# Kernel optimization log

Hardware: AMD Instinct MI355X
Metric: run time of the kernel (lower is better)

Reference implementation:

```python
"""One layer of a hybrid bidirectional encoder trunk (Hymba-style parallel head groups), applied with shared weights to two request batches.

Layer (pre-RMSNorm, plain residual adds):
  h = x + 1/2 * SwiGLU_1(RMSNorm(x))                       # macaron first half-step FFN
  u = RMSNorm(h); [qA,kA,vA,qB,kB,vB] = u @ w_in            # one combined input projection
  oA = dilated sliding-window attention (LongNet mixture of dilations), partial rotary
  oB = 2-D neighbourhood attention over the 64-wide token grid, learned 2-D relative bias
  h = h + concat(RMSNorm(oA), RMSNorm(oB)) @ w_out          # one output projection
  h = h + 1/2 * SwiGLU_2(RMSNorm(h))                       # macaron second half-step FFN
y = RMSNorm_final(h)

Inputs:  x_prompt (BATCH, SEQ, D_MODEL), x_sample (DEC_BATCH, DEC_SEQ, D_MODEL), weights with a leading DEPTH axis.
Outputs: (y_prompt (BATCH, SEQ, D_MODEL), y_sample (DEC_BATCH, DEC_SEQ, D_MODEL)).
"""
import jax, jax.numpy as jnp
from jax import lax

D_MODEL = 4096
BATCH = 2
SEQ = 8192
DEPTH = 1
DEC_BATCH = 2
DEC_SEQ = 4096

HEAD_DIM = 128
N_HEADS_A = 16
N_HEADS_B = 16
WIDTH_A = N_HEADS_A * HEAD_DIM
WIDTH_B = N_HEADS_B * HEAD_DIM
MIX_WIDTH = WIDTH_A + WIDTH_B
D_FF = 11008
DILATED_CONFIGS = ((128, 1), (512, 4), (2048, 16))
BLK = 128
ROPE_THETA = 500000.0
ROT_DIM = HEAD_DIM // 4
GRID_W = 64
WIN_ROWS = 8
WIN_COLS = 16
NORM_EPS = 1e-6
NEG_INF = -1e30


def _rmsnorm(x, g):
    xf = x.astype(jnp.float32)
    y = xf * lax.rsqrt(jnp.mean(xf * xf, axis=-1, keepdims=True) + NORM_EPS)
    return (y * g.astype(jnp.float32)).astype(x.dtype)


def _swiglu(x, w_gate, w_up, w_down):
    return (jax.nn.silu(x @ w_gate) * (x @ w_up)) @ w_down


def _rope_partial(x):
    T = x.shape[1]
    pos = jnp.arange(T, dtype=jnp.float32)
    inv = ROPE_THETA ** (-jnp.arange(0, ROT_DIM, 2, dtype=jnp.float32) / ROT_DIM)
    ang = pos[:, None] * inv[None, :]
    cos = jnp.cos(ang)[None, :, None, :]
    sin = jnp.sin(ang)[None, :, None, :]
    xf = x.astype(jnp.float32)
    x1 = xf[..., :ROT_DIM // 2]
    x2 = xf[..., ROT_DIM // 2:ROT_DIM]
    out = jnp.concatenate([x1 * cos - x2 * sin, x2 * cos + x1 * sin, xf[..., ROT_DIM:]], axis=-1)
    return out.astype(x.dtype)


def _window_partials(q, k, v, half):
    """Centred sliding-window attention |i - j| <= half over axis 2.
    q, k, v: (B, G, L, H, dh). Returns normalised output (B,G,L,H,dh) f32,
    row max m (B,G,L,H) and softmax denominator den (B,G,L,H)."""
    B, G, L, H, dh = q.shape
    Lp = ((L + BLK - 1) // BLK) * BLK
    nb = Lp // BLK
    qb = jnp.pad(q, ((0, 0), (0, 0), (0, Lp - L), (0, 0), (0, 0))).reshape(B, G, nb, BLK, H, dh)
    pad = ((0, 0), (0, 0), (BLK, Lp - L + BLK), (0, 0), (0, 0))
    kp = jnp.pad(k, pad).reshape(B, G, nb + 2, BLK, H, dh)
    vp = jnp.pad(v, pad).reshape(B, G, nb + 2, BLK, H, dh)
    kn = jnp.concatenate([kp[:, :, :-2], kp[:, :, 1:-1], kp[:, :, 2:]], axis=3)
    vn = jnp.concatenate([vp[:, :, :-2], vp[:, :, 1:-1], vp[:, :, 2:]], axis=3)
    blk = jnp.arange(nb)[:, None] * BLK
    qpos = blk + jnp.arange(BLK)[None, :]
    kpos = blk - BLK + jnp.arange(3 * BLK)[None, :]
    valid_k = (kpos >= 0) & (kpos < L)
    mask = (jnp.abs(qpos[:, :, None] - kpos[:, None, :]) <= half) & valid_k[:, None, :]
    s = jnp.einsum('bgnqhd,bgnkhd->bgnhqk', qb, kn).astype(jnp.float32) * (HEAD_DIM ** -0.5)
    s = jnp.where(mask[None, None, :, None], s, NEG_INF)
    m = jnp.max(s, axis=-1)
    p = jnp.exp(s - m[..., None])
    den = jnp.sum(p, axis=-1)
    o = jnp.einsum('bgnhqk,bgnkhd->bgnqhd', p.astype(v.dtype), vn).astype(jnp.float32)
    o = o / jnp.swapaxes(den, -1, -2)[..., None]
    o = o.reshape(B, G, Lp, H, dh)[:, :, :L]
    m = jnp.swapaxes(m, -1, -2).reshape(B, G, Lp, H)[:, :, :L]
    den = jnp.swapaxes(den, -1, -2).reshape(B, G, Lp, H)[:, :, :L]
    return o, m, den


def _dilated_attention(q, k, v):
    """LongNet mixture of dilations, bidirectional. q,k,v: (B,T,H,dh) -> (B,T,H,dh)."""
    B, T, H, dh = q.shape
    outs, ms, dens = [], [], []
    for window, dil in DILATED_CONFIGS:
        half = window // (2 * dil)
        L = T // dil

        def strided(x):
            return x.reshape(B, L, dil, H, dh).transpose(0, 2, 1, 3, 4)

        o, m, den = _window_partials(strided(q), strided(k), strided(v), half)
        outs.append(o.transpose(0, 2, 1, 3, 4).reshape(B, T, H, dh))
        ms.append(m.transpose(0, 2, 1, 3).reshape(B, T, H))
        dens.append(den.transpose(0, 2, 1, 3).reshape(B, T, H))
    m_all = jnp.stack(ms)
    den_all = jnp.stack(dens)
    o_all = jnp.stack(outs)
    w = den_all * jnp.exp(m_all - jnp.max(m_all, axis=0, keepdims=True))
    o = jnp.sum(w[..., None] * o_all, axis=0) / jnp.sum(w, axis=0)[..., None]
    return o.astype(q.dtype)


def _neighbourhood_attention(q, k, v, rel_bias):
    """2-D neighbourhood attention on the (ROWS, GRID_W) grid.
    q,k,v: (B,T,H,dh); rel_bias: (H, 2*WIN_ROWS-1, 2*WIN_COLS-1)."""
    B, T, H, dh = q.shape
    rows = T // GRID_W
    wr = min(WIN_ROWS, rows)
    r = jnp.arange(rows)
    rs = jnp.clip(r - wr // 2, 0, rows - wr)
    row_idx = rs[:, None] + jnp.arange(wr)[None, :]
    c = jnp.arange(GRID_W)
    cs = jnp.clip(c - WIN_COLS // 2, 0, GRID_W - WIN_COLS)
    col_mask = (c[None, :] >= cs[:, None]) & (c[None, :] < cs[:, None] + WIN_COLS)
    qg = q.reshape(B, rows, GRID_W, H, dh)
    kr = k.reshape(B, rows, GRID_W, H, dh)[:, row_idx]
    vr = v.reshape(B, rows, GRID_W, H, dh)[:, row_idx]
    s = jnp.einsum('brqhd,brjkhd->brhqjk', qg, kr).astype(jnp.float32) * (HEAD_DIM ** -0.5)
    dr = row_idx - r[:, None] + (WIN_ROWS - 1)
    dc = jnp.clip(c[None, :] - c[:, None], -(WIN_COLS - 1), WIN_COLS - 1) + (WIN_COLS - 1)
    b = rel_bias.astype(jnp.float32)[:, dr]
    b = b[:, :, :, dc].transpose(1, 0, 3, 2, 4)
    s = s + b[None]
    s = jnp.where(col_mask[None, None, None, :, None, :], s, NEG_INF)
    p = jax.nn.softmax(s.reshape(B, rows, H, GRID_W, wr * GRID_W), axis=-1)
    p = p.reshape(B, rows, H, GRID_W, wr, GRID_W).astype(v.dtype)
    o = jnp.einsum('brhqjk,brjkhd->brqhd', p, vr)
    return o.reshape(B, T, H, dh)


def _layer(h, ffn1_norm, ffn1_w_gate, ffn1_w_up, ffn1_w_down, mix_norm, w_in, nbr_rel_bias,
           out_norm_a, out_norm_b, w_out, ffn2_norm, ffn2_w_gate, ffn2_w_up, ffn2_w_down):
    B, T, _ = h.shape
    h = h + 0.5 * _swiglu(_rmsnorm(h, ffn1_norm), ffn1_w_gate, ffn1_w_up, ffn1_w_down)
    u = _rmsnorm(h, mix_norm)
    qkv = u @ w_in
    splits = [WIDTH_A, 2 * WIDTH_A, 3 * WIDTH_A, 3 * WIDTH_A + WIDTH_B, 3 * WIDTH_A + 2 * WIDTH_B]
    qa, ka, va, qb, kb, vb = jnp.split(qkv, splits, axis=-1)
    heads_a = lambda t: t.reshape(B, T, N_HEADS_A, HEAD_DIM)
    heads_b = lambda t: t.reshape(B, T, N_HEADS_B, HEAD_DIM)
    qa, ka, va = _rope_partial(heads_a(qa)), _rope_partial(heads_a(ka)), heads_a(va)
    oa = _dilated_attention(qa, ka, va).reshape(B, T, WIDTH_A)
    ob = _neighbourhood_attention(heads_b(qb), heads_b(kb), heads_b(vb), nbr_rel_bias).reshape(B, T, WIDTH_B)
    merged = jnp.concatenate([_rmsnorm(oa, out_norm_a), _rmsnorm(ob, out_norm_b)], axis=-1)
    h = h + merged @ w_out
    h = h + 0.5 * _swiglu(_rmsnorm(h, ffn2_norm), ffn2_w_gate, ffn2_w_up, ffn2_w_down)
    return h


def setup_inputs(seed: int = 0) -> dict:
    key = jax.random.key(seed)
    ks = jax.random.split(key, 20)
    f32 = jnp.float32

    def normal(k, shape, scale):
        return jax.random.normal(k, shape, f32) * scale

    def gain(k, width):
        return 1.0 + 0.01 * jax.random.normal(k, (DEPTH, width), f32)

    return {
        "x_prompt": jax.random.normal(ks[0], (BATCH, SEQ, D_MODEL), f32),
        "x_sample": jax.random.normal(ks[1], (DEC_BATCH, DEC_SEQ, D_MODEL), f32),
        "ffn1_norm": gain(ks[2], D_MODEL),
        "ffn1_w_gate": normal(ks[3], (DEPTH, D_MODEL, D_FF), D_MODEL ** -0.5),
        "ffn1_w_up": normal(ks[4], (DEPTH, D_MODEL, D_FF), D_MODEL ** -0.5),
        "ffn1_w_down": normal(ks[5], (DEPTH, D_FF, D_MODEL), D_FF ** -0.5),
        "mix_norm": gain(ks[6], D_MODEL),
        "w_in": normal(ks[7], (DEPTH, D_MODEL, 3 * MIX_WIDTH), D_MODEL ** -0.5),
        "nbr_rel_bias": normal(ks[8], (DEPTH, N_HEADS_B, 2 * WIN_ROWS - 1, 2 * WIN_COLS - 1), 0.1),
        "out_norm_a": gain(ks[9], WIDTH_A),
        "out_norm_b": gain(ks[10], WIDTH_B),
        "w_out": normal(ks[11], (DEPTH, MIX_WIDTH, D_MODEL), MIX_WIDTH ** -0.5),
        "ffn2_norm": gain(ks[12], D_MODEL),
        "ffn2_w_gate": normal(ks[13], (DEPTH, D_MODEL, D_FF), D_MODEL ** -0.5),
        "ffn2_w_up": normal(ks[14], (DEPTH, D_MODEL, D_FF), D_MODEL ** -0.5),
        "ffn2_w_down": normal(ks[15], (DEPTH, D_FF, D_MODEL), D_FF ** -0.5),
        "final_norm": 1.0 + 0.01 * jax.random.normal(ks[16], (D_MODEL,), f32),
    }


def reference(x_prompt, x_sample, ffn1_norm, ffn1_w_gate, ffn1_w_up, ffn1_w_down, mix_norm, w_in,
              nbr_rel_bias, out_norm_a, out_norm_b, w_out, ffn2_norm, ffn2_w_gate, ffn2_w_up,
              ffn2_w_down, final_norm):
    def run(x):
        h = x
        for layer in range(DEPTH):
            h = _layer(h, ffn1_norm[layer], ffn1_w_gate[layer], ffn1_w_up[layer], ffn1_w_down[layer],
                       mix_norm[layer], w_in[layer], nbr_rel_bias[layer], out_norm_a[layer],
                       out_norm_b[layer], w_out[layer], ffn2_norm[layer], ffn2_w_gate[layer],
                       ffn2_w_up[layer], ffn2_w_down[layer])
        return _rmsnorm(h, final_norm)

    y_prompt = run(x_prompt)
    y_sample = run(x_sample)
    return (y_prompt, y_sample)
```

## Files before the change

### kernel.hip

```cpp
#include <hip/hip_runtime.h>
#include <cstdio>
#include <cstdint>

namespace pg8 {
#define PG8_LAS __attribute__((address_space(3)))
typedef unsigned short bf16_t;
typedef short bf16x8 __attribute__((ext_vector_type(8)));
typedef float f32x4 __attribute__((ext_vector_type(4)));
typedef unsigned u32x4 __attribute__((ext_vector_type(4)));
constexpr int BM = 256, BK = 64, HALF = 128, HTB = HALF * BK * 2  , STAGE_BYTES = 8 * HTB, NXCD = 8, WGM = 8;

__host__ __device__ __forceinline__ int lds_byte(int r, int c) { const int st = (r >> 4) * 2 + (c >> 5), rr = r & 15, cc = c & 31, ob = rr * 64 + cc * 2; return st * 1024 + (ob ^ (((ob >> 9) & 1) << 5)); }
__host__ __device__ __forceinline__ void stage_rc(int b, int& R, int& C) { const int st = b / 1024, sb = b % 1024, swz = sb ^ (((sb >> 9) & 1) << 5); R = (st >> 1) * 16 + swz / 64; C = (st & 1) * 32 + (swz % 64) / 2; }
__host__ __device__ __forceinline__ int perm32(int rho) { const int n = rho >> 4, i = rho & 15; return 8 * (i >> 2) + 4 * n + (i & 3); }

struct Unit { int pm, pn; };
struct Gemm { const bf16_t* A; const bf16_t* Bt; int M, N, K; };

struct StaticOrder {
    int nM, nN, nwg, G, c;
    __host__ __device__ void init(int M, int N, int G_, int c_) { nM = M / BM; nN = N / BM; nwg = nM * nN; G = G_; c = c_; }
    __host__ __device__ bool next(int i, Unit& u) const {
        const long L = (long)i * G + c; if (L >= nwg) return false;
        int wgid = (int)L; { const int q = nwg / NXCD, r = nwg % NXCD, xcd = wgid % NXCD, off = wgid / NXCD; wgid = (xcd < r ? xcd * (q + 1) : r * (q + 1) + (xcd - r) * q) + off; }
        const int nig = WGM * nN, gid = wgid / nig, fm = gid * WGM, gsz = (nM - fm) < WGM ? (nM - fm) : WGM;
        u.pm = fm + ((wgid % nig) % gsz); u.pn = (wgid % nig) / gsz; return true;
    }
    __device__ __forceinline__ void a_ready(const Unit&) const {}
    __device__ __forceinline__ void done(const Unit&) const {}
};

__device__ __forceinline__ unsigned cvt_pk_bf16(float lo, float hi) { unsigned r; asm volatile("v_cvt_pk_bf16_f32 %0, %1, %2" : "=v"(r) : "v"(lo), "v"(hi)); return r; }

struct EpiSwiGLU {
    static constexpr bool PERM = true, AFTER_DRAIN = false;
    bf16_t* O; int ldc;
    __device__ __forceinline__ void operator()(const f32x4 (&acc)[2][2][4][2], const Unit& u, int wr, int wc, int fr, int fq) const {
        const int row0 = u.pm * BM + wr * 64 + fr, col0 = u.pn * HALF + wc * 32 + 8 * fq;
#pragma unroll
        for (int ai = 0; ai < 2; ++ai)
#pragma unroll
            for (int m = 0; m < 4; ++m) { bf16_t* rowp = O + (size_t)(row0 + ai * HALF + m * 16) * ldc + col0;
                float hv[8];
#pragma unroll
                for (int n = 0; n < 2; ++n)
#pragma unroll
                    for (int i = 0; i < 4; ++i) { const float g = acc[ai][0][m][n][i], up = acc[ai][1][m][n][i];
                        const float e = __builtin_amdgcn_exp2f(g * -1.4426950408889634f); hv[4 * n + i] = g * __builtin_amdgcn_rcpf(1.0f + e) * up; }
                u32x4 w; w.x = cvt_pk_bf16(hv[0], hv[1]); w.y = cvt_pk_bf16(hv[2], hv[3]); w.z = cvt_pk_bf16(hv[4], hv[5]); w.w = cvt_pk_bf16(hv[6], hv[7]);
                *(u32x4*)rowp = w; }
    }
};
struct EpiRes {
    static constexpr bool PERM = false, AFTER_DRAIN = false;
    const float* base0; const float* base1; int split; float* out; int ldc; float alpha;
    __device__ __forceinline__ void operator()(const f32x4 (&acc)[2][2][4][2], const Unit& u, int wr, int wc, int fr, int fq) const {
        const int col0 = u.pn * BM + wc * 32 + 4 * fq; const int r0 = u.pm * BM;
        const float* bb = (r0 < split) ? base0 + (size_t)r0 * ldc : base1 + (size_t)(r0 - split) * ldc;
        float* ob = out + (size_t)r0 * ldc;
#pragma unroll
        for (int ai = 0; ai < 2; ++ai)
#pragma unroll
            for (int m = 0; m < 4; ++m) { const size_t off = (size_t)(ai * HALF + wr * 64 + m * 16 + fr) * ldc + col0;
#pragma unroll
                for (int bj = 0; bj < 2; ++bj)
#pragma unroll
                    for (int n = 0; n < 2; ++n) { const f32x4 bs = *(const f32x4*)(bb + off + bj * HALF + n * 16); *(f32x4*)(ob + off + bj * HALF + n * 16) = bs + acc[ai][bj][m][n] * alpha; }
                if (m & 1) asm volatile("" ::: "memory"); }
    }
};
struct EpiQKV {
    static constexpr bool PERM = true, AFTER_DRAIN = false;
    bf16_t* O; int ldc; const float* rope;
    __device__ __forceinline__ void operator()(f32x4 (&acc)[2][2][4][2], const Unit& u, int wr, int wc, int fr, int fq) const {
        const int row0 = u.pm * BM + wr * 64 + fr, col0 = u.pn * BM + wc * 32 + 8 * fq;
        if (u.pn < 16 && wc == 0) {
            const float sgn = (fq < 2) ? -1.f : 1.f;
#pragma unroll
            for (int ai = 0; ai < 2; ++ai)
#pragma unroll
                for (int m = 0; m < 4; ++m) { const int row = row0 + ai * HALF + m * 16; const int pos = (row < 16384) ? (row & 8191) : (row & 4095);
                    const f32x4* tb = (const f32x4*)(rope + (size_t)pos * 32 + 16 * (fq & 1));
                    const f32x4 t0 = tb[0], t1 = tb[1], t2 = tb[2], t3 = tb[3];
                    const float cs[8] = {t0[0], t0[2], t1[0], t1[2], t2[0], t2[2], t3[0], t3[2]}, sn[8] = {t0[1], t0[3], t1[1], t1[3], t2[1], t2[3], t3[1], t3[3]};
#pragma unroll
                    for (int bj = 0; bj < 2; ++bj)
#pragma unroll
                        for (int n = 0; n < 2; ++n)
#pragma unroll
                            for (int i = 0; i < 4; ++i) { const float v = acc[ai][bj][m][n][i]; const float pv = __shfl_xor(v, 32); acc[ai][bj][m][n][i] = v * cs[4 * n + i] + sgn * pv * sn[4 * n + i]; } }
        }
#pragma unroll
        for (int ai = 0; ai < 2; ++ai)
#pragma unroll
            for (int m = 0; m < 4; ++m) { bf16_t* rowp = O + (size_t)(row0 + ai * HALF + m * 16) * ldc + col0;
#pragma unroll
                for (int bj = 0; bj < 2; ++bj) { const f32x4 v0 = acc[ai][bj][m][0], v1 = acc[ai][bj][m][1];
                    u32x4 w; w.x = cvt_pk_bf16(v0[0], v0[1]); w.y = cvt_pk_bf16(v0[2], v0[3]); w.z = cvt_pk_bf16(v1[0], v1[1]); w.w = cvt_pk_bf16(v1[2], v1[3]);
// ... 104 lines not shown
        cur = nxt; cA = nA; cB = nB; ++ui;
        if constexpr (ALIGN_EPI) { if (wr == 1) PG8_BAR; }
    }
    PG8_WAIT_V(0);
    if constexpr (!ALIGN_EPI) { if (wr == 0) PG8_BAR; }
    PG8_BAR;
#undef PG8_SA
#undef PG8_SB
#undef PG8_STAGE
#undef PG8_LDA
#undef PG8_LDB
#undef PG8_MMA
#undef PG8_WAIT_V
#undef PG8_WAIT_L
#undef PG8_BAR
#undef PG8_SCHED
}
}

constexpr int NWAVES = 8;
constexpr int D = 4096, FF = 11008, NGU = 2 * FF, NQKV = 12288, HD = 128, WA = 2048;
constexpr int MP = 16384, MS = 8192, M = MP + MS;
constexpr float NORM_EPS = 1e-6f;
constexpr int N_PHASES = 14;
#ifndef MK_N_LAUNCHES
#define MK_N_LAUNCHES 1
#endif

constexpr size_t MiB = 1u << 20;
constexpr size_t WS_CTL = 0, CTL_ZERO_BYTES = 1 * MiB;
constexpr size_t WS_ROPE = 1 * MiB;
constexpr size_t WS_ML = 2 * MiB;
constexpr size_t WS_WGU1 = 8 * MiB;
constexpr size_t WS_WD1 = WS_WGU1 + 172 * MiB;
constexpr size_t WS_WGU2 = WS_WD1 + 86 * MiB;
constexpr size_t WS_WD2 = WS_WGU2 + 172 * MiB;
constexpr size_t WS_WQKV = WS_WD2 + 86 * MiB;
constexpr size_t WS_WO = WS_WQKV + 96 * MiB;
constexpr size_t WS_XN = WS_WO + 32 * MiB;
constexpr size_t WS_BIG = WS_XN + 192 * MiB;
constexpr size_t WS_END = WS_BIG + 576 * MiB;
static_assert((size_t)NGU * D * 2 == 172 * MiB && (size_t)D * FF * 2 == 86 * MiB && (size_t)M * D * 2 == 192 * MiB && (size_t)M * NQKV * 2 == 576 * MiB, "ws map");
constexpr int CW_TMO = 0, CW_CODE = 1, CW_BAR = 4096;

constexpr int RING_OFF = 0, RING_BYTES = 131072;
constexpr int LDSCTL_OFF = RING_BYTES, MISC_OFF = LDSCTL_OFF + 320;
constexpr int LDS_BYTES = 147456;

#define GAS __attribute__((address_space(1)))
#define LAS __attribute__((address_space(3)))
typedef unsigned short bf16;
typedef unsigned v4u __attribute__((ext_vector_type(4)));
typedef unsigned v2u __attribute__((ext_vector_type(2)));
typedef float f32x4 __attribute__((ext_vector_type(4)));
typedef float f32x16 __attribute__((ext_vector_type(16)));
typedef short bf16x8 __attribute__((ext_vector_type(8)));
typedef short s16x4 __attribute__((ext_vector_type(4)));
typedef GAS unsigned gu32;
#define RLX_AGENT __ATOMIC_RELAXED, __HIP_MEMORY_SCOPE_AGENT
__device__ __forceinline__ unsigned cvtpk(float lo, float hi) { unsigned r; asm volatile("v_cvt_pk_bf16_f32 %0, %1, %2" : "=v"(r) : "v"(lo), "v"(hi)); return r; }
__device__ __forceinline__ float bf_lo(unsigned w) { return __uint_as_float(w << 16); }
__device__ __forceinline__ float bf_hi(unsigned w) { return __uint_as_float(w & 0xffff0000u); }

#define XB_TMO      128
#define XB_XCNT(j)  (256  + 64 * (j))
#define XB_XSUB(j)  (1280 + 64 * (j))
// ... 51 lines not shown
            asm volatile("s_waitcnt vmcnt(0)" ::: "memory");
        } else {
            XB_SPIN(xb_ld(&bar[XB_XGEN(b.x)]) == gen, bar);
            __builtin_amdgcn_fence(__ATOMIC_ACQUIRE, "agent");
            asm volatile("s_waitcnt vmcnt(0)" ::: "memory");
        }
    }
    __syncthreads();
}

struct Frame {
    LAS unsigned char* lds;
    volatile LAS unsigned* MISC;
    gu32* ctl;
    int tid, lane, wave;
    int vcu, G;
};
__device__ __forceinline__ float wave_sum(float v) {
#pragma unroll
    for (int o = 1; o < 64; o <<= 1) v += __shfl_xor(v, o);
    return v;
}

__device__ __forceinline__ void tr_item(const float* __restrict__ W, int K, int N, bf16* __restrict__ WT, int mode, int item, int lane) {
    const int nblk = N / 64, kb = item / nblk, nb = item - kb * nblk;
    const int q = lane >> 4, c = lane & 15;
    const float* src = W + (size_t)(64 * kb + 16 * q) * N + 64 * nb + 4 * c;
    f32x4 v[16];
#pragma unroll
    for (int i = 0; i < 16; ++i) v[i] = __builtin_nontemporal_load((const f32x4*)(src + (size_t)i * N));
#pragma unroll
    for (int j = 0; j < 4; ++j) {
        const int n = 64 * nb + 4 * c + j;
        const int row = (mode == 0) ? n : (256 * (n >> 7) + (n & 127) + (mode == 2 ? 128 : 0));
        v4u w0, w1;
        w0.x = cvtpk(v[0][j], v[1][j]); w0.y = cvtpk(v[2][j], v[3][j]); w0.z = cvtpk(v[4][j], v[5][j]); w0.w = cvtpk(v[6][j], v[7][j]);
        w1.x = cvtpk(v[8][j], v[9][j]); w1.y = cvtpk(v[10][j], v[11][j]); w1.z = cvtpk(v[12][j], v[13][j]); w1.w = cvtpk(v[14][j], v[15][j]);
        bf16* dst = WT + (size_t)row * K + 64 * kb + 16 * q;
        *(v4u*)dst = w0; *(v4u*)(dst + 8) = w1;
    }
}
__device__ __forceinline__ void rms_row_to_bf16(const float* __restrict__ xrow, const float* __restrict__ g, bf16* __restrict__ orow, int lane) {
    const f32x4* xr = (const f32x4*)xrow + lane; const f32x4* gr = (const f32x4*)g + lane;
    f32x4 v[16]; float s = 0.f;
#pragma unroll
    for (int j = 0; j < 16; ++j) { v[j] = xr[64 * j]; s += (v[j].x * v[j].x + v[j].y * v[j].y) + (v[j].z * v[j].z + v[j].w * v[j].w); }
    const float r = 1.0f / sqrtf(wave_sum(s) * (1.f / D) + NORM_EPS);
    v2u* o8 = (v2u*)orow + lane;
#pragma unroll
    for (int j = 0; j < 16; ++j) { const f32x4 gg = gr[64 * j]; v2u w; w.x = cvtpk(v[j].x * r * gg.x, v[j].y * r * gg.y); w.y = cvtpk(v[j].z * r * gg.z, v[j].w * r * gg.w); o8[64 * j] = w; }
}

namespace att {
constexpr int QLD = NQKV;
constexpr int SHM = 16384;
constexpr int LDS_V = 0, LDS_K = 2 * SHM, LDS_TBL = 4 * SHM, TBL_PITCH = 128, TBL_BYTES = 15 * TBL_PITCH * 4;
constexpr float SCALE = 0.08838834764831845f, LOG2E = 1.4426950408889634f, C2 = SCALE * LOG2E;
#define KSWZ(row, colB) ((row) * 256 + ((colB) ^ (((row) & 7) << 4)))
__device__ __forceinline__ int v_st(int k, int c) { const int kk = (k & ~0xC) | ((k & 4) << 1) | ((k & 8) >> 1); return ((kk >> 3) * 4 + (c >> 5)) * 512 + ((kk & 7) * 32 + (c & 31)) * 2; }
__device__ __forceinline__ int v_rd_base(int lane) { return ((lane & 3) << 3) | (((lane >> 2) & 3) << 6) | (((lane >> 4) & 1) << 5) | (((lane >> 5) & 1) << 8); }

template <int MODE, int CFG>
__device__ __forceinline__ void unit(const bf16* __restrict__ qkv, bf16* __restrict__ O, float* __restrict__ ML, const float* __restrict__ relbias,
                                     LAS unsigned char* lds, int seqbase, int T, int h, int j) {
    const int tid = threadIdx.x, wid = __builtin_amdgcn_readfirstlane(tid >> 6), lane = tid & 63, r32 = lane & 31, hi = lane >> 5;
    const int sr = tid >> 4, sc = (tid & 15) * 8;
    constexpr int dil = (MODE == 0) ? (CFG == 0 ? 1 : (CFG == 1 ? 4 : 16)) : 1;
    constexpr int QOFF = (MODE == 0) ? 0 : 6144, KOFF = (MODE == 0) ? 2048 : 8192, VOFF = (MODE == 0) ? 4096 : 10240, OOFF = (MODE == 0) ? 0 : 2048;
    int tq, t_lo, t_hi, tokA, g = 0;
    int a_lo, a_hi;
    int qrow = 0, rs = 0;
    if constexpr (MODE == 0) {
        const int L = T / dil, nb = L / 256; g = j / nb; const int l0 = (j - g * nb) * 256;
// ... 128 lines not shown
        const float a = l_o * __builtin_amdgcn_exp2f(m_o - mx), a2 = __builtin_amdgcn_exp2f(m_run - mx);
        const float Lt = a + a2 * l_tot, inv = 1.0f / Lt;
        wa = a * inv; wb = a2 * inv;
        if (CFG == 1 && hi == 0) { mlp[0] = mx; mlp[1] = Lt; }
    } else {
        wb = 1.0f / l_tot;
        if (MODE == 0 && hi == 0) { mlp[0] = m_run; mlp[1] = l_tot; }
    }
#pragma unroll
    for (int d0 = 0; d0 < 4; ++d0)
#pragma unroll
        for (int rq = 0; rq < 4; ++rq) { v2u* p = (v2u*)(orow + 32 * d0 + 8 * rq);
            float x0 = o[d0][4 * rq] * wb, x1 = o[d0][4 * rq + 1] * wb, x2 = o[d0][4 * rq + 2] * wb, x3 = o[d0][4 * rq + 3] * wb;
            if constexpr (MODE == 0 && CFG > 0) { const v2u old = *p; x0 += wa * bf_lo(old.x); x1 += wa * bf_hi(old.x); x2 += wa * bf_lo(old.y); x3 += wa * bf_hi(old.y); }
            v2u w; w.x = cvtpk(x0, x1); w.y = cvtpk(x2, x3); *p = w; }
}
#undef KSWZ
}

struct Args { const float* in[17]; float* out; unsigned char* ws; int ph_lo, ph_hi; };
static_assert(sizeof(Args) == 17 * 8 + 8 + 8 + 8, "Args has no padding");

template <int CFG>
__device__ __forceinline__ void attn_subphase(Frame& F, const bf16* QKV, bf16* XN, float* ML, const float* relbias) {
    const int x = blockIdx.x & 7, jl = blockIdx.x >> 3;
    for (int i = 0; i < 6; ++i) {
        const int u = x * 192 + jl + 32 * i; int s, h, j, T, sb;
        if (u < 1024) { s = u >> 9; h = (u >> 5) & 15; j = u & 31; T = 8192; sb = s * 8192; }
        else { const int v = u - 1024; s = v >> 8; h = (v >> 4) & 15; j = v & 15; T = 4096; sb = MP + s * 4096; }
        att::unit<0, CFG>(QKV, XN, ML, relbias, F.lds + RING_OFF, sb, T, h, j);
    }
    for (int i = 0; i < 2; ++i) {
        const int u = 512 * CFG + x * 64 + jl + 32 * i; int s, h, j, T, sb;
        if (u < 1024) { s = u >> 9; h = (u >> 5) & 15; j = u & 31; T = 8192; sb = s * 8192; }
        else { const int v = u - 1024; s = v >> 8; h = (v >> 4) & 15; j = v & 15; T = 4096; sb = MP + s * 4096; }
        att::unit<1, 0>(QKV, XN, ML, relbias, F.lds + RING_OFF, sb, T, h, j);
    }
}

__global__ void __launch_bounds__(NWAVES * 64, 2) mega_fwd(Args args) {
    extern __shared__ __attribute__((aligned(16))) unsigned char lds[];
    Frame F;
    F.lds = (LAS unsigned char*)lds;
    F.MISC = (volatile LAS unsigned*)(F.lds + MISC_OFF);
    F.tid = threadIdx.x; F.lane = F.tid & 63; F.wave = __builtin_amdgcn_readfirstlane(F.tid >> 6);
    F.G = gridDim.x; { const int bx = blockIdx.x; F.vcu = (F.G % 8 == 0) ? (bx % 8) * (F.G / 8) + bx / 8 : bx; }
    unsigned char* ws = args.ws;
    F.ctl = (gu32*)(ws + WS_CTL);
    for (int u = F.tid; u < (LDS_BYTES - LDSCTL_OFF) / 4; u += NWAVES * 64) ((LAS unsigned*)(F.lds + LDSCTL_OFF))[u] = 0u;
    __syncthreads();
    XcdBarrier bar; bar.bar = (unsigned*)(F.ctl + CW_BAR); bar.x = 0; bar.st = nullptr;
    if (MK_N_LAUNCHES == 1) bar = xcd_barrier_post((unsigned*)(F.ctl + CW_BAR), F.MISC + 8);
    const int lo = args.ph_lo, hi = args.ph_hi;
#define IN(k) (lo <= (k) && (k) < hi)
#define SEAM(k) do { if (IN(k) && IN((k) + 1)) xcd_barrier(bar); } while (0)

    const float* x_p = args.in[0]; const float* x_s = args.in[1];
    float* out = args.out;
    bf16* Wgu1 = (bf16*)(ws + WS_WGU1); bf16* Wd1 = (bf16*)(ws + WS_WD1); bf16* Wgu2 = (bf16*)(ws + WS_WGU2); bf16* Wd2 = (bf16*)(ws + WS_WD2);
    bf16* Wqkv = (bf16*)(ws + WS_WQKV); bf16* Wo = (bf16*)(ws + WS_WO);
    bf16* XN = (bf16*)(ws + WS_XN); bf16* BIG = (bf16*)(ws + WS_BIG);
    float* ROPE = (float*)(ws + WS_ROPE); float* ML = (float*)(ws + WS_ML);
    const int gw = F.vcu * NWAVES + F.wave, NGW = F.G * NWAVES;

    if (IN(0)) {
        constexpr int I_G = (D / 64) * (FF / 64), I_D = (FF / 64) * (D / 64), I_QKV = (D / 64) * (NQKV / 64), I_O = (D / 64) * (D / 64);
        constexpr int NITEMS = 6 * I_G + I_QKV + I_O;
        for (int it = gw; it < NITEMS; it += NGW) {
            int r = it;
            if (r < I_G) { tr_item(args.in[3], D, FF, Wgu1, 1, r, F.lane); continue; } r -= I_G;
            if (r < I_G) { tr_item(args.in[4], D, FF, Wgu1, 2, r, F.lane); continue; } r -= I_G;
            if (r < I_D) { tr_item(args.in[5], FF, D, Wd1, 0, r, F.lane); continue; } r -= I_D;
            if (r < I_QKV) { tr_item(args.in[7], D, NQKV, Wqkv, 0, r, F.lane); continue; } r -= I_QKV;
            if (r < I_O) { tr_item(args.in[11], D, D, Wo, 0, r, F.lane); continue; } r -= I_O;
            if (r < I_G) { tr_item(args.in[13], D, FF, Wgu2, 1, r, F.lane); continue; } r -= I_G;
            if (r < I_G) { tr_item(args.in[14], D, FF, Wgu2, 2, r, F.lane); continue; } r -= I_G;
            tr_item(args.in[15], FF, D, Wd2, 0, r, F.lane);
        }
        for (int e = blockIdx.x * (NWAVES * 64) + F.tid; e < 8192 * 16; e += F.G * NWAVES * 64) {
            const int pos = e >> 4, i = e & 15;
            const float inv = powf(500000.0f, -(float)(2 * i) / 32.0f);
            const float ang = (float)pos * inv;
            const double rev = (double)ang * 0.15915494309189535;
            const float fr = (float)(rev - rint(rev));
            ROPE[2 * e] = __builtin_amdgcn_cosf(fr); ROPE[2 * e + 1] = __builtin_amdgcn_sinf(fr);
        }
        for (int m = gw; m < M; m += NGW) rms_row_to_bf16(m < MP ? x_p + (size_t)m * D : x_s + (size_t)(m - MP) * D, args.in[2], XN + (size_t)m * D, F.lane);
    }
    SEAM(0);
    if (IN(1)) {
        pg8::Gemm g{XN, Wgu1, M, NGU, D}; pg8::StaticOrder S; S.init(M, NGU, F.G, (int)blockIdx.x);
        pg8::EpiSwiGLU E{BIG, FF};
        pg8::gemm_phase<pg8::EpiSwiGLU, pg8::StaticOrder, true, true>(F.lds + RING_OFF, g, S, E);
    }
    SEAM(1);
    if (IN(2)) {
        pg8::Gemm g{BIG, Wd1, M, D, FF}; pg8::StaticOrder S; S.init(M, D, F.G, (int)blockIdx.x);
        pg8::EpiRes E{x_p, x_s, MP, out, D, 0.5f};
        pg8::gemm_phase<pg8::EpiRes, pg8::StaticOrder, true, true>(F.lds + RING_OFF, g, S, E);
    }
    SEAM(2);
    if (IN(3)) { for (int m = gw; m < M; m += NGW) rms_row_to_bf16(out + (size_t)m * D, args.in[6], XN + (size_t)m * D, F.lane); }
    SEAM(3);
    if (IN(4)) {
        pg8::Gemm g{XN, Wqkv, M, NQKV, D}; pg8::StaticOrder S; S.init(M, NQKV, F.G, (int)blockIdx.x);
        pg8::EpiQKV E{BIG, NQKV, ROPE};
        pg8::gemm_phase<pg8::EpiQKV, pg8::StaticOrder, true, true>(F.lds + RING_OFF, g, S, E);
    }
    SEAM(4);
    if (IN(5)) attn_subphase<0>(F, BIG, XN, ML, args.in[8]);
    SEAM(5);
    if (IN(6)) attn_subphase<1>(F, BIG, XN, ML, args.in[8]);
    SEAM(6);
    if (IN(7)) attn_subphase<2>(F, BIG, XN, ML, args.in[8]);
    SEAM(7);
    if (IN(8)) {
        const float* ga = args.in[9]; const float* gb = args.in[10];
        for (int m = gw; m < M; m += NGW) {
            v4u* rp = (v4u*)(XN + (size_t)m * D) + F.lane; v4u v[8]; float sa = 0.f, sb = 0.f;
#pragma unroll
            for (int j = 0; j < 8; ++j) { v[j] = rp[64 * j]; const float q = (bf_lo(v[j].x) * bf_lo(v[j].x) + bf_hi(v[j].x) * bf_hi(v[j].x)) + (bf_lo(v[j].y) * bf_lo(v[j].y) + bf_hi(v[j].y) * bf_hi(v[j].y))
                    + (bf_lo(v[j].z) * bf_lo(v[j].z) + bf_hi(v[j].z) * bf_hi(v[j].z)) + (bf_lo(v[j].w) * bf_lo(v[j].w) + bf_hi(v[j].w) * bf_hi(v[j].w)); if (j < 4) sa += q; else sb += q; }
            const float ra = 1.0f / sqrtf(wave_sum(sa) * (1.f / WA) + NORM_EPS), rb = 1.0f / sqrtf(wave_sum(sb) * (1.f / WA) + NORM_EPS);
#pragma unroll
            for (int j = 0; j < 8; ++j) { const float r = (j < 4) ? ra : rb; const float* gp = ((j < 4) ? ga : gb) + 8 * F.lane + 512 * (j & 3);
                const f32x4 g0 = *(const f32x4*)gp, g1 = *(const f32x4*)(gp + 4); v4u w;
                w.x = cvtpk(bf_lo(v[j].x) * r * g0.x, bf_hi(v[j].x) * r * g0.y); w.y = cvtpk(bf_lo(v[j].y) * r * g0.z, bf_hi(v[j].y) * r * g0.w);
                w.z = cvtpk(bf_lo(v[j].z) * r * g1.x, bf_hi(v[j].z) * r * g1.y); w.w = cvtpk(bf_lo(v[j].w) * r * g1.z, bf_hi(v[j].w) * r * g1.w);
                rp[64 * j] = w; }
        }
    }
    SEAM(8);
    if (IN(9)) {
        pg8::Gemm g{XN, Wo, M, D, D}; pg8::StaticOrder S; S.init(M, D, F.G, (int)blockIdx.x);
        pg8::EpiRes E{out, out, M, out, D, 1.0f};
        pg8::gemm_phase<pg8::EpiRes, pg8::StaticOrder, true, true>(F.lds + RING_OFF, g, S, E);
    }
    SEAM(9);
    if (IN(10)) { for (int m = gw; m < M; m += NGW) rms_row_to_bf16(out + (size_t)m * D, args.in[12], XN + (size_t)m * D, F.lane); }
    SEAM(10);
    if (IN(11)) {
        pg8::Gemm g{XN, Wgu2, M, NGU, D}; pg8::StaticOrder S; S.init(M, NGU, F.G, (int)blockIdx.x);
        pg8::EpiSwiGLU E{BIG, FF};
        pg8::gemm_phase<pg8::EpiSwiGLU, pg8::StaticOrder, true, true>(F.lds + RING_OFF, g, S, E);
    }
    SEAM(11);
    if (IN(12)) {
        pg8::Gemm g{BIG, Wd2, M, D, FF}; pg8::StaticOrder S; S.init(M, D, F.G, (int)blockIdx.x);
        pg8::EpiRes E{out, out, M, out, D, 0.5f};
        pg8::gemm_phase<pg8::EpiRes, pg8::StaticOrder, true, true>(F.lds + RING_OFF, g, S, E);
    }
    SEAM(12);
    if (IN(13)) {
        const float* gfin = args.in[16];
        unsigned bad = (__hip_atomic_load(F.ctl + CW_BAR + XB_TMO, RLX_AGENT) != 0u);
        for (int m = gw; m < M; m += NGW) {
            f32x4* xr = (f32x4*)(out + (size_t)m * D) + F.lane; const f32x4* gr = (const f32x4*)gfin + F.lane;
            f32x4 v[16]; float s = 0.f;
#pragma unroll
            for (int j = 0; j < 16; ++j) { v[j] = xr[64 * j]; s += (v[j].x * v[j].x + v[j].y * v[j].y) + (v[j].z * v[j].z + v[j].w * v[j].w); }
            float r = 1.0f / sqrtf(wave_sum(s) * (1.f / D) + NORM_EPS);
            if (bad) r = __builtin_nanf("");
#pragma unroll
            for (int j = 0; j < 16; ++j) { const f32x4 gg = gr[64 * j]; xr[64 * j] = v[j] * r * gg; }
        }
    }
#undef IN
#undef SEAM
}

extern "C" void kernel_launch(void* const* d_in, const int* in_sizes, int n_in, void* d_out, int out_size, void* d_ws, size_t ws_size, hipStream_t stream) {
    static int grid = 0;
    if (grid == 0) {
        if (n_in != 17 || in_sizes[0] != MP * D || in_sizes[1] != MS * D || out_size != M * D || ws_size < WS_END) {
            fprintf(stderr, "kernel_launch: unexpected shapes (n_in %d, in0 %d, in1 %d, out %d, ws %zu < %zu); nothing launched\n", n_in, n_in > 0 ? in_sizes[0] : -1, n_in > 1 ? in_sizes[1] : -1, out_size, ws_size, (size_t)WS_END);
            grid = -1; return; }
        int dev = 0, cus = 0, per_cu = 0;
        if (hipGetDevice(&dev) != hipSuccess || hipDeviceGetAttribute(&cus, hipDeviceAttributeMultiprocessorCount, dev) != hipSuccess) { grid = -1; return; }
        if (hipFuncSetAttribute((const void*)mega_fwd, hipFuncAttributeMaxDynamicSharedMemorySize, LDS_BYTES) != hipSuccess) { fprintf(stderr, "kernel_launch: hipFuncSetAttribute failed\n"); grid = -1; return; }
        if (hipOccupancyMaxActiveBlocksPerMultiprocessor(&per_cu, (const void*)mega_fwd, NWAVES * 64, LDS_BYTES) != hipSuccess || per_cu < 1)
            fprintf(stderr, "kernel_launch: note: occupancy query reports %d workgroups per CU\n", per_cu);
        (void)hipGetLastError();
        grid = cus;
        if (grid != 256) fprintf(stderr, "kernel_launch: note: %d CUs\n", grid);
    }
    if (grid < 0) return;
    if (hipMemsetAsync((char*)d_ws + WS_CTL, 0, CTL_ZERO_BYTES, stream) != hipSuccess) { fprintf(stderr, "kernel_launch: memset failed\n"); return; }
// ... 13 lines not shown
```

Measured before the change: 14.28 ms.

## Fold RMSNorm gains into weights and fuse row norms into GEMM epilogues

The standalone RMSNorm passes before the QKV and FFN2 GEMMs are removed, cutting the phase count from 14 to 12. Norm gains are folded into the transposed weights, and the residual stream is kept in bf16 instead of fp32. Each residual GEMM epilogue now accumulates per-row sums of squares with atomics, and the next GEMM epilogue scales its accumulators by the reciprocal RMS. This saves full-tensor read/write passes and barriers. In exchange it adds atomics, bf16 rounding of the residual, and feeds the GEMMs unnormalized activations, which may change accuracy.

```diff
diff --git a/kernel.hip b/kernel.hip
--- a/kernel.hip
+++ b/kernel.hip
@@ -34,46 +34,72 @@
 
 struct EpiSwiGLU {
     static constexpr bool PERM = true, AFTER_DRAIN = false;
-    bf16_t* O; int ldc;
+    bf16_t* O; int ldc; const float* ss;
     __device__ __forceinline__ void operator()(const f32x4 (&acc)[2][2][4][2], const Unit& u, int wr, int wc, int fr, int fq) const {
         const int row0 = u.pm * BM + wr * 64 + fr, col0 = u.pn * HALF + wc * 32 + 8 * fq;
+        float rs[2][4];
 #pragma unroll
         for (int ai = 0; ai < 2; ++ai)
 #pragma unroll
+            for (int m = 0; m < 4; ++m) rs[ai][m] = ss[row0 + ai * HALF + m * 16];
+#pragma unroll
+        for (int ai = 0; ai < 2; ++ai)
+#pragma unroll
             for (int m = 0; m < 4; ++m) { bf16_t* rowp = O + (size_t)(row0 + ai * HALF + m * 16) * ldc + col0;
+                const float r = __builtin_amdgcn_rsqf(rs[ai][m] * (1.0f / 4096.0f) + 1e-6f);
                 float hv[8];
 #pragma unroll
                 for (int n = 0; n < 2; ++n)
 #pragma unroll
-                    for (int i = 0; i < 4; ++i) { const float g = acc[ai][0][m][n][i], up = acc[ai][1][m][n][i];
+                    for (int i = 0; i < 4; ++i) { const float g = acc[ai][0][m][n][i] * r, up = acc[ai][1][m][n][i] * r;
                         const float e = __builtin_amdgcn_exp2f(g * -1.4426950408889634f); hv[4 * n + i] = g * __builtin_amdgcn_rcpf(1.0f + e) * up; }
                 u32x4 w; w.x = cvt_pk_bf16(hv[0], hv[1]); w.y = cvt_pk_bf16(hv[2], hv[3]); w.z = cvt_pk_bf16(hv[4], hv[5]); w.w = cvt_pk_bf16(hv[6], hv[7]);
                 *(u32x4*)rowp = w; }
     }
 };
-struct EpiRes {
-    static constexpr bool PERM = false, AFTER_DRAIN = false;
-    const float* base0; const float* base1; int split; float* out; int ldc; float alpha;
+__device__ __forceinline__ float bflo(unsigned w) { return __uint_as_float(w << 16); }
+__device__ __forceinline__ float bfhi(unsigned w) { return __uint_as_float(w & 0xffff0000u); }
+template <bool FINAL> struct EpiResBf {
+    static constexpr bool PERM = true, AFTER_DRAIN = false;
+    bf16_t* R; float* out; float alpha; float* ssq;
     __device__ __forceinline__ void operator()(const f32x4 (&acc)[2][2][4][2], const Unit& u, int wr, int wc, int fr, int fq) const {
-        const int col0 = u.pn * BM + wc * 32 + 4 * fq; const int r0 = u.pm * BM;
-        const float* bb = (r0 < split) ? base0 + (size_t)r0 * ldc : base1 + (size_t)(r0 - split) * ldc;
-        float* ob = out + (size_t)r0 * ldc;
-#pragma unroll
-        for (int ai = 0; ai < 2; ++ai)
-#pragma unroll
-            for (int m = 0; m < 4; ++m) { const size_t off = (size_t)(ai * HALF + wr * 64 + m * 16 + fr) * ldc + col0;
-#pragma unroll
-                for (int bj = 0; bj < 2; ++bj)
-#pragma unroll
-                    for (int n = 0; n < 2; ++n) { const f32x4 bs = *(const f32x4*)(bb + off + bj * HALF + n * 16); *(f32x4*)(ob + off + bj * HALF + n * 16) = bs + acc[ai][bj][m][n] * alpha; }
-                if (m & 1) asm volatile("" ::: "memory"); }
+        const int row0 = u.pm * BM + wr * 64 + fr, col0 = u.pn * BM + wc * 32 + 8 * fq;
+#pragma unroll
+        for (int ai = 0; ai < 2; ++ai) {
+            u32x4 old[4][2];
+#pragma unroll
+            for (int m = 0; m < 4; ++m)
+#pragma unroll
+                for (int bj = 0; bj < 2; ++bj) old[m][bj] = *(const u32x4*)(R + (size_t)(row0 + ai * HALF + m * 16) * 4096 + col0 + bj * HALF);
+#pragma unroll
+            for (int m = 0; m < 4; ++m) { const int row = row0 + ai * HALF + m * 16; float sq = 0.f;
+#pragma unroll
+                for (int bj = 0; bj < 2; ++bj) { const u32x4 o = old[m][bj]; const f32x4 a0 = acc[ai][bj][m][0], a1 = acc[ai][bj][m][1];
+                    const float h0 = bflo(o.x) + alpha * a0[0], h1 = bfhi(o.x) + alpha * a0[1], h2 = bflo(o.y) + alpha * a0[2], h3 = bfhi(o.y) + alpha * a0[3];
+                    const float h4 = bflo(o.z) + alpha * a1[0], h5 = bfhi(o.z) + alpha * a1[1], h6 = bflo(o.w) + alpha * a1[2], h7 = bfhi(o.w) + alpha * a1[3];
+                    sq += (h0 * h0 + h1 * h1) + (h2 * h2 + h3 * h3) + (h4 * h4 + h5 * h5) + (h6 * h6 + h7 * h7);
+                    if constexpr (FINAL) { float* op = out + (size_t)row * 4096 + col0 + bj * HALF; *(f32x4*)op = (f32x4){h0, h1, h2, h3}; *(f32x4*)(op + 4) = (f32x4){h4, h5, h6, h7}; }
+                    else { u32x4 w; w.x = cvt_pk_bf16(h0, h1); w.y = cvt_pk_bf16(h2, h3); w.z = cvt_pk_bf16(h4, h5); w.w = cvt_pk_bf16(h6, h7);
+                        *(u32x4*)(R + (size_t)row * 4096 + col0 + bj * HALF) = w; } }
+                sq += __shfl_xor(sq, 16); sq += __shfl_xor(sq, 32);
+                if (fq == 0) unsafeAtomicAdd(ssq + row, sq); }
+            asm volatile("" ::: "memory");
+        }
     }
 };
 struct EpiQKV {
     static constexpr bool PERM = true, AFTER_DRAIN = false;
-    bf16_t* O; int ldc; const float* rope;
+    bf16_t* O; int ldc; const float* rope; const float* ss;
     __device__ __forceinline__ void operator()(f32x4 (&acc)[2][2][4][2], const Unit& u, int wr, int wc, int fr, int fq) const {
         const int row0 = u.pm * BM + wr * 64 + fr, col0 = u.pn * BM + wc * 32 + 8 * fq;
+#pragma unroll
+        for (int ai = 0; ai < 2; ++ai)
+#pragma unroll
+            for (int m = 0; m < 4; ++m) { const float r = __builtin_amdgcn_rsqf(ss[row0 + ai * HALF + m * 16] * (1.0f / 4096.0f) + 1e-6f);
+#pragma unroll
+                for (int bj = 0; bj < 2; ++bj)
+#pragma unroll
+                    for (int n = 0; n < 2; ++n) acc[ai][bj][m][n] *= r; }
         if (u.pn < 16 && wc == 0) {
             const float sgn = (fq < 2) ? -1.f : 1.f;
 #pragma unroll
@@ -224,7 +250,7 @@
 constexpr int D = 4096, FF = 11008, NGU = 2 * FF, NQKV = 12288, HD = 128, WA = 2048;
 constexpr int MP = 16384, MS = 8192, M = MP + MS;
 constexpr float NORM_EPS = 1e-6f;
-constexpr int N_PHASES = 14;
+constexpr int N_PHASES = 12;
 #ifndef MK_N_LAUNCHES
 #define MK_N_LAUNCHES 1
 #endif
@@ -240,10 +266,13 @@
 constexpr size_t WS_WQKV = WS_WD2 + 86 * MiB;
 constexpr size_t WS_WO = WS_WQKV + 96 * MiB;
 constexpr size_t WS_XN = WS_WO + 32 * MiB;
+constexpr size_t WS_MG = WS_WGU1;
 constexpr size_t WS_BIG = WS_XN + 192 * MiB;
 constexpr size_t WS_END = WS_BIG + 576 * MiB;
 static_assert((size_t)NGU * D * 2 == 172 * MiB && (size_t)D * FF * 2 == 86 * MiB && (size_t)M * D * 2 == 192 * MiB && (size_t)M * NQKV * 2 == 576 * MiB, "ws map");
 constexpr int CW_TMO = 0, CW_CODE = 1, CW_BAR = 4096;
+constexpr size_t WS_SS = 64 * 1024;
+static_assert(WS_SS + 4 * (size_t)M * 4 <= CTL_ZERO_BYTES && (CW_BAR + 3456) * 4 <= WS_SS, "ctl map");
 
 constexpr int RING_OFF = 0, RING_BYTES = 131072;
 constexpr int LDSCTL_OFF = RING_BYTES, MISC_OFF = LDSCTL_OFF + 320;
@@ -341,13 +370,16 @@
     return v;
 }
 
-__device__ __forceinline__ void tr_item(const float* __restrict__ W, int K, int N, bf16* __restrict__ WT, int mode, int item, int lane) {
+__device__ __forceinline__ void tr_item(const float* __restrict__ W, int K, int N, bf16* __restrict__ WT, int mode, const float* __restrict__ gk, int item, int lane) {
     const int nblk = N / 64, kb = item / nblk, nb = item - kb * nblk;
     const int q = lane >> 4, c = lane & 15;
     const float* src = W + (size_t)(64 * kb + 16 * q) * N + 64 * nb + 4 * c;
     f32x4 v[16];
 #pragma unroll
     for (int i = 0; i < 16; ++i) v[i] = __builtin_nontemporal_load((const f32x4*)(src + (size_t)i * N));
+    if (gk) { const f32x4* gp = (const f32x4*)(gk + 64 * kb + 16 * q);
+#pragma unroll
+        for (int i4 = 0; i4 < 4; ++i4) { const f32x4 gg = gp[i4]; v[4 * i4] *= gg.x; v[4 * i4 + 1] *= gg.y; v[4 * i4 + 2] *= gg.z; v[4 * i4 + 3] *= gg.w; } }
 #pragma unroll
     for (int j = 0; j < 4; ++j) {
         const int n = 64 * nb + 4 * c + j;
@@ -359,15 +391,16 @@
         *(v4u*)dst = w0; *(v4u*)(dst + 8) = w1;
     }
 }
-__device__ __forceinline__ void rms_row_to_bf16(const float* __restrict__ xrow, const float* __restrict__ g, bf16* __restrict__ orow, int lane) {
-    const f32x4* xr = (const f32x4*)xrow + lane; const f32x4* gr = (const f32x4*)g + lane;
+__device__ __forceinline__ void cvt_row_to_bf16(const float* __restrict__ xrow, bf16* __restrict__ orow, float* __restrict__ ssq, int lane) {
+    const f32x4* xr = (const f32x4*)xrow + lane;
     f32x4 v[16]; float s = 0.f;
 #pragma unroll
-    for (int j = 0; j < 16; ++j) { v[j] = xr[64 * j]; s += (v[j].x * v[j].x + v[j].y * v[j].y) + (v[j].z * v[j].z + v[j].w * v[j].w); }
-    const float r = 1.0f / sqrtf(wave_sum(s) * (1.f / D) + NORM_EPS);
+    for (int j = 0; j < 16; ++j) { v[j] = __builtin_nontemporal_load(xr + 64 * j); s += (v[j].x * v[j].x + v[j].y * v[j].y) + (v[j].z * v[j].z + v[j].w * v[j].w); }
+    s = wave_sum(s);
     v2u* o8 = (v2u*)orow + lane;
 #pragma unroll
-    for (int j = 0; j < 16; ++j) { const f32x4 gg = gr[64 * j]; v2u w; w.x = cvtpk(v[j].x * r * gg.x, v[j].y * r * gg.y); w.y = cvtpk(v[j].z * r * gg.z, v[j].w * r * gg.w); o8[64 * j] = w; }
+    for (int j = 0; j < 16; ++j) { v2u w; w.x = cvtpk(v[j].x, v[j].y); w.y = cvtpk(v[j].z, v[j].w); o8[64 * j] = w; }
+    if (lane == 0) *ssq = s;
 }
 
 namespace att {
@@ -542,19 +575,19 @@
 static_assert(sizeof(Args) == 17 * 8 + 8 + 8 + 8, "Args has no padding");
 
 template <int CFG>
-__device__ __forceinline__ void attn_subphase(Frame& F, const bf16* QKV, bf16* XN, float* ML, const float* relbias) {
+__device__ __forceinline__ void attn_subphase(Frame& F, const bf16* QKV, bf16* MG, float* ML, const float* relbias) {
     const int x = blockIdx.x & 7, jl = blockIdx.x >> 3;
     for (int i = 0; i < 6; ++i) {
         const int u = x * 192 + jl + 32 * i; int s, h, j, T, sb;
         if (u < 1024) { s = u >> 9; h = (u >> 5) & 15; j = u & 31; T = 8192; sb = s * 8192; }
         else { const int v = u - 1024; s = v >> 8; h = (v >> 4) & 15; j = v & 15; T = 4096; sb = MP + s * 4096; }
-        att::unit<0, CFG>(QKV, XN, ML, relbias, F.lds + RING_OFF, sb, T, h, j);
+        att::unit<0, CFG>(QKV, MG, ML, relbias, F.lds + RING_OFF, sb, T, h, j);
     }
     for (int i = 0; i < 2; ++i) {
         const int u = 512 * CFG + x * 64 + jl + 32 * i; int s, h, j, T, sb;
         if (u < 1024) { s = u >> 9; h = (u >> 5) & 15; j = u & 31; T = 8192; sb = s * 8192; }
         else { const int v = u - 1024; s = v >> 8; h = (v >> 4) & 15; j = v & 15; T = 4096; sb = MP + s * 4096; }
-        att::unit<1, 0>(QKV, XN, ML, relbias, F.lds + RING_OFF, sb, T, h, j);
+        att::unit<1, 0>(QKV, MG, ML, relbias, F.lds + RING_OFF, sb, T, h, j);
     }
 }
 
@@ -579,7 +612,8 @@
     float* out = args.out;
     bf16* Wgu1 = (bf16*)(ws + WS_WGU1); bf16* Wd1 = (bf16*)(ws + WS_WD1); bf16* Wgu2 = (bf16*)(ws + WS_WGU2); bf16* Wd2 = (bf16*)(ws + WS_WD2);
     bf16* Wqkv = (bf16*)(ws + WS_WQKV); bf16* Wo = (bf16*)(ws + WS_WO);
-    bf16* XN = (bf16*)(ws + WS_XN); bf16* BIG = (bf16*)(ws + WS_BIG);
+    bf16* R = (bf16*)(ws + WS_XN); bf16* MG = (bf16*)(ws + WS_MG); bf16* BIG = (bf16*)(ws + WS_BIG);
+    float* SS = (float*)(ws + WS_SS);
     float* ROPE = (float*)(ws + WS_ROPE); float* ML = (float*)(ws + WS_ML);
     const int gw = F.vcu * NWAVES + F.wave, NGW = F.G * NWAVES;
 
@@ -588,14 +622,14 @@
         constexpr int NITEMS = 6 * I_G + I_QKV + I_O;
         for (int it = gw; it < NITEMS; it += NGW) {
             int r = it;
-            if (r < I_G) { tr_item(args.in[3], D, FF, Wgu1, 1, r, F.lane); continue; } r -= I_G;
-            if (r < I_G) { tr_item(args.in[4], D, FF, Wgu1, 2, r, F.lane); continue; } r -= I_G;
-            if (r < I_D) { tr_item(args.in[5], FF, D, Wd1, 0, r, F.lane); continue; } r -= I_D;
-            if (r < I_QKV) { tr_item(args.in[7], D, NQKV, Wqkv, 0, r, F.lane); continue; } r -= I_QKV;
-            if (r < I_O) { tr_item(args.in[11], D, D, Wo, 0, r, F.lane); continue; } r -= I_O;
-            if (r < I_G) { tr_item(args.in[13], D, FF, Wgu2, 1, r, F.lane); continue; } r -= I_G;
-            if (r < I_G) { tr_item(args.in[14], D, FF, Wgu2, 2, r, F.lane); continue; } r -= I_G;
-            tr_item(args.in[15], FF, D, Wd2, 0, r, F.lane);
+            if (r < I_G) { tr_item(args.in[3], D, FF, Wgu1, 1, args.in[2], r, F.lane); continue; } r -= I_G;
+            if (r < I_G) { tr_item(args.in[4], D, FF, Wgu1, 2, args.in[2], r, F.lane); continue; } r -= I_G;
+            if (r < I_D) { tr_item(args.in[5], FF, D, Wd1, 0, nullptr, r, F.lane); continue; } r -= I_D;
+            if (r < I_QKV) { tr_item(args.in[7], D, NQKV, Wqkv, 0, args.in[6], r, F.lane); continue; } r -= I_QKV;
+            if (r < I_O) { tr_item(args.in[11], D, D, Wo, 0, nullptr, r, F.lane); continue; } r -= I_O;
+            if (r < I_G) { tr_item(args.in[13], D, FF, Wgu2, 1, args.in[12], r, F.lane); continue; } r -= I_G;
+            if (r < I_G) { tr_item(args.in[14], D, FF, Wgu2, 2, args.in[12], r, F.lane); continue; } r -= I_G;
+            tr_item(args.in[15], FF, D, Wd2, 0, nullptr, r, F.lane);
         }
         for (int e = blockIdx.x * (NWAVES * 64) + F.tid; e < 8192 * 16; e += F.G * NWAVES * 64) {
             const int pos = e >> 4, i = e & 15;
@@ -605,39 +639,37 @@
             const float fr = (float)(rev - rint(rev));
             ROPE[2 * e] = __builtin_amdgcn_cosf(fr); ROPE[2 * e + 1] = __builtin_amdgcn_sinf(fr);
         }
-        for (int m = gw; m < M; m += NGW) rms_row_to_bf16(m < MP ? x_p + (size_t)m * D : x_s + (size_t)(m - MP) * D, args.in[2], XN + (size_t)m * D, F.lane);
+        for (int m = gw; m < M; m += NGW) cvt_row_to_bf16(m < MP ? x_p + (size_t)m * D : x_s + (size_t)(m - MP) * D, R + (size_t)m * D, SS + m, F.lane);
     }
     SEAM(0);
     if (IN(1)) {
-        pg8::Gemm g{XN, Wgu1, M, NGU, D}; pg8::StaticOrder S; S.init(M, NGU, F.G, (int)blockIdx.x);
-        pg8::EpiSwiGLU E{BIG, FF};
+        pg8::Gemm g{R, Wgu1, M, NGU, D}; pg8::StaticOrder S; S.init(M, NGU, F.G, (int)blockIdx.x);
+        pg8::EpiSwiGLU E{BIG, FF, SS};
         pg8::gemm_phase<pg8::EpiSwiGLU, pg8::StaticOrder, true, true>(F.lds + RING_OFF, g, S, E);
     }
     SEAM(1);
     if (IN(2)) {
         pg8::Gemm g{BIG, Wd1, M, D, FF}; pg8::StaticOrder S; S.init(M, D, F.G, (int)blockIdx.x);
-        pg8::EpiRes E{x_p, x_s, MP, out, D, 0.5f};
-        pg8::gemm_phase<pg8::EpiRes, pg8::StaticOrder, true, true>(F.lds + RING_OFF, g, S, E);
+        pg8::EpiResBf<false> E{R, nullptr, 0.5f, SS + M};
+        pg8::gemm_phase<pg8::EpiResBf<false>, pg8::StaticOrder, true, true>(F.lds + RING_OFF, g, S, E);
     }
     SEAM(2);
-    if (IN(3)) { for (int m = gw; m < M; m += NGW) rms_row_to_bf16(out + (size_t)m * D, args.in[6], XN + (size_t)m * D, F.lane); }
+    if (IN(3)) {
+        pg8::Gemm g{R, Wqkv, M, NQKV, D}; pg8::StaticOrder S; S.init(M, NQKV, F.G, (int)blockIdx.x);
+        pg8::EpiQKV E{BIG, NQKV, ROPE, SS + M};
+        pg8::gemm_phase<pg8::EpiQKV, pg8::StaticOrder, true, true>(F.lds + RING_OFF, g, S, E);
+    }
     SEAM(3);
-    if (IN(4)) {
-        pg8::Gemm g{XN, Wqkv, M, NQKV, D}; pg8::StaticOrder S; S.init(M, NQKV, F.G, (int)blockIdx.x);
-        pg8::EpiQKV E{BIG, NQKV, ROPE};
-        pg8::gemm_phase<pg8::EpiQKV, pg8::StaticOrder, true, true>(F.lds + RING_OFF, g, S, E);
-    }
+    if (IN(4)) attn_subphase<0>(F, BIG, MG, ML, args.in[8]);
     SEAM(4);
-    if (IN(5)) attn_subphase<0>(F, BIG, XN, ML, args.in[8]);
+    if (IN(5)) attn_subphase<1>(F, BIG, MG, ML, args.in[8]);
     SEAM(5);
-    if (IN(6)) attn_subphase<1>(F, BIG, XN, ML, args.in[8]);
+    if (IN(6)) attn_subphase<2>(F, BIG, MG, ML, args.in[8]);
     SEAM(6);
-    if (IN(7)) attn_subphase<2>(F, BIG, XN, ML, args.in[8]);
-    SEAM(7);
-    if (IN(8)) {
+    if (IN(7)) {
         const float* ga = args.in[9]; const float* gb = args.in[10];
         for (int m = gw; m < M; m += NGW) {
-            v4u* rp = (v4u*)(XN + (size_t)m * D) + F.lane; v4u v[8]; float sa = 0.f, sb = 0.f;
+            v4u* rp = (v4u*)(MG + (size_t)m * D) + F.lane; v4u v[8]; float sa = 0.f, sb = 0.f;
 #pragma unroll
             for (int j = 0; j < 8; ++j) { v[j] = rp[64 * j]; const float q = (bf_lo(v[j].x) * bf_lo(v[j].x) + bf_hi(v[j].x) * bf_hi(v[j].x)) + (bf_lo(v[j].y) * bf_lo(v[j].y) + bf_hi(v[j].y) * bf_hi(v[j].y))
                     + (bf_lo(v[j].z) * bf_lo(v[j].z) + bf_hi(v[j].z) * bf_hi(v[j].z)) + (bf_lo(v[j].w) * bf_lo(v[j].w) + bf_hi(v[j].w) * bf_hi(v[j].w)); if (j < 4) sa += q; else sb += q; }
@@ -650,39 +682,40 @@
                 rp[64 * j] = w; }
         }
     }
+    SEAM(7);
+    if (IN(8)) {
+        pg8::Gemm g{MG, Wo, M, D, D}; pg8::StaticOrder S; S.init(M, D, F.G, (int)blockIdx.x);
+        pg8::EpiResBf<false> E{R, nullptr, 1.0f, SS + 2 * M};
+        pg8::gemm_phase<pg8::EpiResBf<false>, pg8::StaticOrder, true, true>(F.lds + RING_OFF, g, S, E);
+    }
     SEAM(8);
     if (IN(9)) {
-        pg8::Gemm g{XN, Wo, M, D, D}; pg8::StaticOrder S; S.init(M, D, F.G, (int)blockIdx.x);
-        pg8::EpiRes E{out, out, M, out, D, 1.0f};
-        pg8::gemm_phase<pg8::EpiRes, pg8::StaticOrder, true, true>(F.lds + RING_OFF, g, S, E);
+        pg8::Gemm g{R, Wgu2, M, NGU, D}; pg8::StaticOrder S; S.init(M, NGU, F.G, (int)blockIdx.x);
+        pg8::EpiSwiGLU E{BIG, FF, SS + 2 * M};
+        pg8::gemm_phase<pg8::EpiSwiGLU, pg8::StaticOrder, true, true>(F.lds + RING_OFF, g, S, E);
     }
     SEAM(9);
-    if (IN(10)) { for (int m = gw; m < M; m += NGW) rms_row_to_bf16(out + (size_t)m * D, args.in[12], XN + (size_t)m * D, F.lane); }
+    if (IN(10)) {
+        pg8::Gemm g{BIG, Wd2, M, D, FF}; pg8::StaticOrder S; S.init(M, D, F.G, (int)blockIdx.x);
+        pg8::EpiResBf<true> E{R, out, 0.5f, SS + 3 * M};
+        pg8::gemm_phase<pg8::EpiResBf<true>, pg8::StaticOrder, true, true>(F.lds + RING_OFF, g, S, E);
+    }
     SEAM(10);
     if (IN(11)) {
-        pg8::Gemm g{XN, Wgu2, M, NGU, D}; pg8::StaticOrder S; S.init(M, NGU, F.G, (int)blockIdx.x);
-        pg8::EpiSwiGLU E{BIG, FF};
-        pg8::gemm_phase<pg8::EpiSwiGLU, pg8::StaticOrder, true, true>(F.lds + RING_OFF, g, S, E);
-    }
-    SEAM(11);
-    if (IN(12)) {
-        pg8::Gemm g{BIG, Wd2, M, D, FF}; pg8::StaticOrder S; S.init(M, D, F.G, (int)blockIdx.x);
-        pg8::EpiRes E{out, out, M, out, D, 0.5f};
-        pg8::gemm_phase<pg8::EpiRes, pg8::StaticOrder, true, true>(F.lds + RING_OFF, g, S, E);
-    }
-    SEAM(12);
-    if (IN(13)) {
         const float* gfin = args.in[16];
         unsigned bad = (__hip_atomic_load(F.ctl + CW_BAR + XB_TMO, RLX_AGENT) != 0u);
+        const f32x4* gr = (const f32x4*)gfin + F.lane; f32x4 gg[16];
+#pragma unroll
+        for (int j = 0; j < 16; ++j) gg[j] = gr[64 * j];
         for (int m = gw; m < M; m += NGW) {
-            f32x4* xr = (f32x4*)(out + (size_t)m * D) + F.lane; const f32x4* gr = (const f32x4*)gfin + F.lane;
-            f32x4 v[16]; float s = 0.f;
-#pragma unroll
-            for (int j = 0; j < 16; ++j) { v[j] = xr[64 * j]; s += (v[j].x * v[j].x + v[j].y * v[j].y) + (v[j].z * v[j].z + v[j].w * v[j].w); }
-            float r = 1.0f / sqrtf(wave_sum(s) * (1.f / D) + NORM_EPS);
+            f32x4* xr = (f32x4*)(out + (size_t)m * D) + F.lane;
+            float r = __builtin_amdgcn_rsqf(SS[3 * M + m] * (1.f / D) + NORM_EPS);
             if (bad) r = __builtin_nanf("");
-#pragma unroll
-            for (int j = 0; j < 16; ++j) { const f32x4 gg = gr[64 * j]; xr[64 * j] = v[j] * r * gg; }
+            f32x4 v[16];
+#pragma unroll
+            for (int j = 0; j < 16; ++j) v[j] = xr[64 * j];
+#pragma unroll
+            for (int j = 0; j < 16; ++j) xr[64 * j] = v[j] * r * gg[j];
         }
     }
 #undef IN
```

Measured after the change: 14.00 ms. No clear change (-1.9%).
